# Optimization experiments

Measured on AMD Instinct MI355X. Metric: run time of the kernel, lower is better.

## Reference

```python
import math
import jax
import jax.numpy as jnp
from jax import lax
import numpy as np


D_MODEL = 1024
BATCH = 8
SEQ = 2048
DEPTH = 2

CTX_LEN = 256
GRID_W = 64
HEAD_DIM = 64
ROPE_AXIS_DIM = HEAD_DIM // 2
ROPE_THETA = 10000.0
Q_BLOCK = 128
WINDOW = 128
A_Q_HEADS = 8
A_KV_HEADS = 2
A_GROUP = A_Q_HEADS // A_KV_HEADS
A_WIDTH = A_Q_HEADS * HEAD_DIM
B_HEADS = 4
B_V_DIM = 2 * HEAD_DIM
B_WIDTH = B_HEADS * B_V_DIM
IN_SIZES = (A_WIDTH, A_KV_HEADS * HEAD_DIM, A_KV_HEADS * HEAD_DIM,
            B_HEADS * 2 * HEAD_DIM, B_HEADS * 2 * HEAD_DIM, B_WIDTH)
RW_HEADS = D_MODEL // HEAD_DIM
DECAY_LORA = 64
ICLR_LORA = 64
GATE_LORA = 160
LNX_EPS = 64e-5
N_EXPERTS = 256
TOP_K = 8
N_GROUPS = 8
TOPK_GROUPS = 4
EXPERT_FF = 256
SHARED_FF = 256
ROUTED_SCALE = 2.5
MOE_BLOCK = 128
LN_EPS = 1e-5
SUBLN_EPS = 1e-5
N_ATT = (DEPTH + 1) // 2
N_RWKV = DEPTH // 2
DEEPNORM_ALPHA = (2 * DEPTH) ** 0.25
DEEPNORM_BETA = (8 * DEPTH) ** -0.25
NEG_INF = -1e30


def layer_norm(x, g, b):
    xf = x.astype(jnp.float32)
    mu = jnp.mean(xf, -1, keepdims=True)
    var = jnp.mean(jnp.square(xf - mu), -1, keepdims=True)
    return ((xf - mu) * lax.rsqrt(var + LN_EPS)).astype(x.dtype) * g + b


def modulate(x, shift, scale):
    return x * (1.0 + scale) + shift


def axial_rope(n):
    rows = n // GRID_W
    row = jnp.repeat(jnp.arange(rows), GRID_W).astype(jnp.float32)
    col = jnp.tile(jnp.arange(GRID_W), rows).astype(jnp.float32)
    inv = ROPE_THETA ** (-jnp.arange(0, ROPE_AXIS_DIM, 2, dtype=jnp.float32) / ROPE_AXIS_DIM)
    ar = row[:, None] * inv
    ac = col[:, None] * inv
    ang = jnp.concatenate([ar, ar, ac, ac], -1)
    return jnp.cos(ang), jnp.sin(ang)


def rot_half(x):
    x1, x2 = jnp.split(x, 2, axis=-1)
    return jnp.concatenate([-x2, x1], -1)


def apply_axial_rope(x, cos, sin):
    shape = (x.shape[1],) + (1,) * (x.ndim - 3) + (HEAD_DIM,)
    cos = cos.reshape(shape).astype(x.dtype)
    sin = sin.reshape(shape).astype(x.dtype)
    rot = jnp.concatenate([rot_half(x[..., :ROPE_AXIS_DIM]), rot_half(x[..., ROPE_AXIS_DIM:])], -1)
    return x * cos + rot * sin


def window_sink_attention(q, k, v, k_ctx, v_ctx, sink):
    Bn, S = q.shape[0], q.shape[1]
    nb = S // Q_BLOCK
    L = k_ctx.shape[1]
    scale = HEAD_DIM ** -0.5
    qb = q.reshape(Bn, nb, Q_BLOCK, A_KV_HEADS, A_GROUP, HEAD_DIM)

    def band(t):
        tp = jnp.pad(t, ((0, 0), (Q_BLOCK, Q_BLOCK), (0, 0), (0, 0)))
        tp = tp.reshape(Bn, nb + 2, Q_BLOCK, A_KV_HEADS, HEAD_DIM)
        return jnp.concatenate([tp[:, :-2], tp[:, 1:-1], tp[:, 2:]], axis=2)

    kw, vw = band(k), band(v)
    s_win = jnp.einsum('bnqhgd,bnkhd->bnhgqk', qb, kw).astype(jnp.float32) * scale
    s_ctx = jnp.einsum('bnqhgd,bchd->bnhgqc', qb, k_ctx).astype(jnp.float32) * scale
    qi = jnp.arange(nb)[:, None, None] * Q_BLOCK + jnp.arange(Q_BLOCK)[None, :, None]
    kj = (jnp.arange(nb)[:, None, None] - 1) * Q_BLOCK + jnp.arange(3 * Q_BLOCK)[None, None, :]
    valid = (jnp.abs(qi - kj) <= WINDOW) & (kj >= 0) & (kj < S)
    s_win = jnp.where(valid[None, :, None, None], s_win, NEG_INF)
    sink_col = jnp.broadcast_to(sink.astype(jnp.float32)[None, None, :, :, None, None], s_ctx.shape[:-1] + (1,))
    p = jax.nn.softmax(jnp.concatenate([sink_col, s_ctx, s_win], -1), axis=-1).astype(v.dtype)
    o = (jnp.einsum('bnhgqc,bchd->bnqhgd', p[..., 1:1 + L], v_ctx)
         + jnp.einsum('bnhgqk,bnkhd->bnqhgd', p[..., 1 + L:], vw))
    return o.reshape(Bn, S, A_WIDTH)


def ctx_sink_attention(q, k, v, sink):
    Bn, L = q.shape[0], q.shape[1]
    s = jnp.einsum('bqhgd,bkhd->bhgqk', q, k).astype(jnp.float32) * HEAD_DIM ** -0.5
    sink_col = jnp.broadcast_to(sink.astype(jnp.float32)[None, :, :, None, None], s.shape[:-1] + (1,))
    p = jax.nn.softmax(jnp.concatenate([sink_col, s], -1), axis=-1)[..., 1:].astype(v.dtype)
    return jnp.einsum('bhgqk,bkhd->bqhgd', p, v).reshape(Bn, L, A_WIDTH)


def diff_lambda(lam_vecs, lam_init):
    lv = lam_vecs.astype(jnp.float32)
    return jnp.exp(jnp.sum(lv[0] * lv[1])) - jnp.exp(jnp.sum(lv[2] * lv[3])) + lam_init


def diff_attend(q, k, v, lam):
    s = jnp.einsum('bqhmd,bkhmd->bhmqk', q, k).astype(jnp.float32) * HEAD_DIM ** -0.5
    p = jax.nn.softmax(s, axis=-1)
    a = (p[:, :, 0] - lam * p[:, :, 1]).astype(v.dtype)
    return jnp.einsum('bhqk,bkhe->bqhe', a, v)


def diff_attention_blocks(q, k, v, lam):
    Bn, S = q.shape[0], q.shape[1]
    nb = S // Q_BLOCK
    qb = jnp.moveaxis(q.reshape(Bn, nb, Q_BLOCK, B_HEADS, 2, HEAD_DIM), 1, 0)
    o = lax.map(lambda qq: diff_attend(qq, k, v, lam), qb)
    return jnp.moveaxis(o, 0, 1).reshape(Bn, S, B_HEADS, B_V_DIM)


def diff_head_norm(o, g, lam_init):
    of = o.astype(jnp.float32)
    of = of * lax.rsqrt(jnp.mean(of * of, -1, keepdims=True) + SUBLN_EPS)
    return of.astype(o.dtype) * g * (1.0 - lam_init)


def split_cols(h, sizes):
    offs = np.cumsum(sizes)[:-1]
    return jnp.split(h, [int(o) for o in offs], axis=-1)


def attn_mixer(u_ctx, u_lat, w_in, w_out, sink, lam_vecs, subln_g, lam_init, cos, sin, emit_ctx):
    Bn, L = u_ctx.shape[0], u_ctx.shape[1]
    S = u_lat.shape[1]
    N = L + S
    h = jnp.concatenate([u_ctx, u_lat], 1) @ w_in
    qa, ka, va, qb, kb, vb = split_cols(h, IN_SIZES)
    qa = qa.reshape(Bn, N, A_KV_HEADS, A_GROUP, HEAD_DIM)
    ka = ka.reshape(Bn, N, A_KV_HEADS, HEAD_DIM)
    va = va.reshape(Bn, N, A_KV_HEADS, HEAD_DIM)
    qb = qb.reshape(Bn, N, B_HEADS, 2, HEAD_DIM)
    kb = kb.reshape(Bn, N, B_HEADS, 2, HEAD_DIM)
    vb = vb.reshape(Bn, N, B_HEADS, B_V_DIM)
    qa_l = apply_axial_rope(qa[:, L:], cos, sin)
    ka_l = apply_axial_rope(ka[:, L:], cos, sin)
    qb_l = apply_axial_rope(qb[:, L:], cos, sin)
    kb_l = apply_axial_rope(kb[:, L:], cos, sin)
    ka_c, va_c, kb_c = ka[:, :L], va[:, :L], kb[:, :L]
    lam = diff_lambda(lam_vecs, lam_init)
    oa_l = window_sink_attention(qa_l, ka_l, va[:, L:], ka_c, va_c, sink)
    kb_all = jnp.concatenate([kb_c, kb_l], 1)
    ob_l = diff_head_norm(diff_attention_blocks(qb_l, kb_all, vb, lam), subln_g, lam_init)
    o_lat = jnp.concatenate([oa_l, ob_l.reshape(Bn, S, B_WIDTH)], -1) @ w_out
    if not emit_ctx:
        return None, o_lat
    oa_c = ctx_sink_attention(qa[:, :L], ka_c, va_c, sink)
    ob_c = diff_head_norm(diff_attend(qb[:, :L], kb_c, vb[:, :L], lam), subln_g, lam_init)
    o_ctx = jnp.concatenate([oa_c, ob_c.reshape(Bn, L, B_WIDTH)], -1) @ w_out
    return o_ctx, o_lat


def centred_shift_delta(x):
    xp = jnp.pad(x, ((0, 0), (1, 1), (0, 0)))
    return 0.5 * (xp[:, :-2] + xp[:, 2:]) - x


def wkv_scan(state0, seq, reverse, emit):
    def step(st, inp):
        r, w, k, v, a, b = inp
        sa = jnp.einsum('bhvk,bhk->bhv', st, a)
        st = st * w[:, :, None, :] + sa[..., None] * b[:, :, None, :] + v[..., None] * k[:, :, None, :]
        y = jnp.einsum('bhvk,bhk->bhv', st, r) if emit else None
        return st, y
    return lax.scan(step, state0, seq, reverse=reverse)


def rwkv7_bidir_mixer(u_ctx, u_lat, mu, w_rkv, w_out, dec0, dec1, dec2, icl0, icl1, icl2,
                      gate1, gate2, k_k, k_a, r_k, lnx, emit_ctx):
    Bn, L, D = u_ctx.shape
    u = jnp.concatenate([u_ctx, u_lat], 1)
    Nt = u.shape[1]
    dx = jnp.concatenate([centred_shift_delta(u_ctx), centred_shift_delta(u_lat)], 1)
    xr, xw, xk, xv, xa, xg = [u + dx * mu[m] for m in range(6)]
    r, k, v = xr @ w_rkv[0], xk @ w_rkv[1], xv @ w_rkv[2]
    g = jax.nn.sigmoid(xg @ gate1) @ gate2

    def heads(t):
        return t.astype(jnp.float32).reshape(Bn, Nt, RW_HEADS, HEAD_DIM)

    r_h, k_h, v_h = heads(r), heads(k), heads(v)
    kk = heads(k * k_k)
    kk = kk * lax.rsqrt(jnp.maximum(jnp.sum(kk * kk, -1, keepdims=True), 1e-24))
    k_a_h = k_a.astype(jnp.float32).reshape(RW_HEADS, HEAD_DIM)
    state0 = jnp.zeros((Bn, RW_HEADS, HEAD_DIM, HEAD_DIM), jnp.float32)
    y_lat_dirs, y_ctx_dirs, k_dirs = [], [], []
    for d in range(2):
        logw = -jax.nn.softplus(-(dec0[d] + jnp.tanh(xw @ dec1[d]) @ dec2[d])) - 0.5
        decay = jnp.exp(-jnp.exp(heads(logw)))
        a = heads(jax.nn.sigmoid(icl0[d] + (xa @ icl1[d]) @ icl2[d]))
        k_d = k_h * (1.0 + (a - 1.0) * k_a_h)
        k_dirs.append(k_d)
        seq = tuple(jnp.swapaxes(t, 0, 1) for t in (r_h, decay, k_d, v_h, -kk, kk * a))
        rev = d == 1
        s_ctx, y_c = wkv_scan(state0, tuple(t[:L] for t in seq), rev, emit_ctx)
        _, y_l = wkv_scan(s_ctx, tuple(t[L:] for t in seq), rev, True)
        y_lat_dirs.append(y_l)
        y_ctx_dirs.append(y_c)
    y_lat = y_lat_dirs[0] + y_lat_dirs[1]
    if emit_ctx:
        y = jnp.concatenate([y_ctx_dirs[0] + y_ctx_dirs[1], y_lat], 0)
        lo = 0
    else:
        y = y_lat
        lo = L
    y = jnp.swapaxes(y, 0, 1)
    ym = jnp.mean(y, -1, keepdims=True)
    yv = jnp.mean(jnp.square(y - ym), -1, keepdims=True)
    n_out = y.shape[1]
    yn = ((y - ym) * lax.rsqrt(yv + LNX_EPS)).reshape(Bn, n_out, D) * lnx[0] + lnx[1]
    k_sum = k_dirs[0] + k_dirs[1]
    bonus = jnp.sum(r_h[:, lo:] * k_sum[:, lo:] * r_k, -1, keepdims=True) * v_h[:, lo:]
    o = ((yn + bonus.reshape(Bn, n_out, D)).astype(u.dtype) * g[:, lo:]) @ w_out
# ... rest of the reference not shown
```

## Files before the change

kernel.hip:

```cpp
#include <hip/hip_runtime.h>
#include <cstdio>
#include <cstdint>

#ifndef MK_ONE_LAUNCH
#define MK_ONE_LAUNCH 1
#endif

typedef unsigned short u16;
typedef short s16x8 __attribute__((ext_vector_type(8)));
typedef short s16x4 __attribute__((ext_vector_type(4)));
typedef short v4i16_t __attribute__((ext_vector_type(4)));
typedef float f32x4 __attribute__((ext_vector_type(4)));
typedef float f32x2 __attribute__((ext_vector_type(2)));
typedef unsigned u32x4 __attribute__((ext_vector_type(4)));
typedef unsigned u32x2 __attribute__((ext_vector_type(2)));
typedef int i32x4 __attribute__((ext_vector_type(4)));
typedef __bf16 bf16x2_t __attribute__((ext_vector_type(2)));
#define LAS __attribute__((address_space(3)))
#define DI __device__ __forceinline__
typedef LAS unsigned char* ldsp;

#define XB_TMO      128
#define XB_XCNT(j)  (256  + 64 * (j))
#define XB_XSUB(j)  (1280 + 64 * (j))
// ... 117 lines not shown
constexpr size_t WB_EIN  = al256(WB_G2 + (size_t)192 * 1024 * 2);
constexpr size_t WB_EOUT = al256(WB_EIN + (size_t)2 * 256 * 1024 * 512 * 2);
constexpr size_t WB_SIN  = al256(WB_EOUT + (size_t)2 * 256 * 256 * 1024 * 2);
constexpr size_t WB_SOUT = al256(WB_SIN + (size_t)2 * 1024 * 512 * 2);
constexpr int NPMAX = T * 8 + 256 * 256;
constexpr size_t WT_IN   = al256(WB_SOUT + (size_t)2 * 256 * 1024 * 2);
constexpr size_t WT_OUT  = al256(WT_IN + (size_t)2 * 257 * 512 * 1024 * 2);
constexpr size_t WS_HG   = al256(WT_OUT + (size_t)2 * 257 * 1024 * 256 * 2);
constexpr size_t WS_AROW = al256(WS_HG + (size_t)(NPMAX + T) * 256 * 2);
constexpr size_t WS_RTK2 = al256(WS_AROW + (size_t)NPMAX * 4);
constexpr size_t WS_RW2  = al256(WS_RTK2 + (size_t)NPMAX * 4);
constexpr size_t WS_END  = al256(WS_RW2 + (size_t)NPMAX * 4);

constexpr int LDS_BASE = 256;
constexpr int A_STR = 144;
constexpr int B_STR = 528;
constexpr int LDS_AS = LDS_BASE;
constexpr int LDS_BS = LDS_AS + 128 * A_STR;
constexpr int LDS_HS = LDS_BS + 64 * B_STR;
constexpr int LDS_MISC = LDS_HS + 128 * B_STR;
constexpr int LDS_BYTES = 152 * 1024;

struct Params {
    const float* in[34];
    float* out;
    unsigned char* ws;
    int ph_lo, ph_hi;
};

DI float bf2f(u16 x) { return __uint_as_float(((unsigned)x) << 16); }
DI unsigned pack2(float a, float b) { f32x2 v = {a, b}; bf16x2_t r = __builtin_convertvector(v, bf16x2_t); return __builtin_bit_cast(unsigned, r); }
DI u16 f2bf(float a) { return (u16)(pack2(a, 0.f) & 0xffffu); }
DI s16x4 vtr(const LAS unsigned char* p) { return __builtin_bit_cast(s16x4, __builtin_amdgcn_ds_read_tr16_b64_v4i16((LAS v4i16_t*)p)); }
DI float sigmoidf_(float x) { return 1.f / (1.f + __expf(-x)); }
DI float siluf_(float x) { return x / (1.f + __expf(-x)); }
DI float wsum64(float v) { v += __shfl_xor(v, 32); v += __shfl_xor(v, 16); v += __shfl_xor(v, 8); v += __shfl_xor(v, 4); v += __shfl_xor(v, 2); v += __shfl_xor(v, 1); return v; }
DI float wsum16(float v) { v += __shfl_xor(v, 8); v += __shfl_xor(v, 4); v += __shfl_xor(v, 2); v += __shfl_xor(v, 1); return v; }
DI const float* mods_ptr(const Params& p, int layer, int mrow, int j) { return (const float*)(p.ws + WS_MODS) + ((size_t)(layer * 9 + mrow) * 6 + j) * 1024; }
DI f32x4 ld_bf4(const u16* p) { const u32x2 v = *(const u32x2*)p; return (f32x4){bf2f((u16)(v[0] & 0xffffu)), bf2f((u16)(v[0] >> 16)), bf2f((u16)(v[1] & 0xffffu)), bf2f((u16)(v[1] >> 16))}; }
DI int modrow_of(int row) { int b = row / NTOK; int n = row - b * NTOK; return n < CTXL ? 8 : b; }

template <int ASTR>
DI void mma_ktile(f32x4 (&acc)[4][4], const LAS unsigned char* a_ptr, const LAS unsigned char* b_ptr) {
#pragma unroll
    for (int ks = 0; ks < 2; ++ks) {
        s16x8 a[4], b[4];
#pragma unroll
        for (int mt = 0; mt < 4; ++mt) a[mt] = *(const LAS s16x8*)(a_ptr + mt * 16 * ASTR + ks * 64);
#pragma unroll
        for (int nt = 0; nt < 4; ++nt) {
            s16x4 lo = vtr(b_ptr + ks * 32 * B_STR + nt * 32);
            s16x4 hi = vtr(b_ptr + ks * 32 * B_STR + 4 * B_STR + nt * 32);
            b[nt] = (s16x8){lo[0], lo[1], lo[2], lo[3], hi[0], hi[1], hi[2], hi[3]};
        }
#pragma unroll
        for (int mt = 0; mt < 4; ++mt)
#pragma unroll
            for (int nt = 0; nt < 4; ++nt)
                acc[mt][nt] = __builtin_amdgcn_mfma_f32_16x16x32_bf16(a[mt], b[nt], acc[mt][nt], 0, 0, 0);
    }
}

template <bool HAS_A, int ASTR, class ALoad, class BLoad>
DI void gemm_kloop(ldsp lds, int nkt, const ALoad& aload, const BLoad& bload, f32x4 (&acc)[4][4], const LAS unsigned char* a_res) {
    const int tid = threadIdx.x, lane = tid & 63, wave = tid >> 6, wr = wave >> 2, wc = wave & 3;
    ldsp As = lds + LDS_AS; ldsp Bs = lds + LDS_BS;
    const LAS unsigned char* a_ptr = HAS_A ? (As + (wr * 64 + (lane & 15)) * ASTR + (lane >> 4) * 16)
                                           : (a_res + (wr * 64 + (lane & 15)) * ASTR + (lane >> 4) * 16);
// ... 271 lines not shown
    DI void store(int, int grow, int col, const f32x4& v0, const f32x4& v1, const f32x4&, const f32x4&) const {
        const int mr = modrow_of(grow);
        const float* m2 = modbase + ((size_t)(layer * 9 + mr) * 6 + 2) * 1024 + col;
        const size_t o = (size_t)grow * D + col;
        const f32x4 h0 = *(const f32x4*)(h + o), h1 = *(const f32x4*)(h + o + 4);
        *(f32x4*)(z + o) = ALPHA * h0 + *(const f32x4*)m2 * v0;
        *(f32x4*)(z + o + 4) = ALPHA * h1 + *(const f32x4*)(m2 + 4) * v1;
    }
};
template <int ACT>
struct EpiBf16 {
    u16* out; int ld; int nvalid;
    DI void ctx(int, f32x4& a, f32x4& b) const { a = (f32x4){0.f, 0.f, 0.f, 0.f}; b = a; }
    DI void pre(f32x4 (&)[4][4], int, int, int) const {}
    DI void store(int, int grow, int col, f32x4 v0, f32x4 v1, const f32x4&, const f32x4&) const {
        if (col >= ld) return;
#pragma unroll
        for (int e = 0; e < 4; ++e) {
            if (ACT == 1) { v0[e] = tanhf(v0[e]); v1[e] = tanhf(v1[e]); }
            else if (ACT == 2) { v0[e] = sigmoidf_(v0[e]); v1[e] = sigmoidf_(v1[e]); }
        }
        if (col >= nvalid) { v0 = (f32x4){0.f, 0.f, 0.f, 0.f}; v1 = v0; }
        *(u32x4*)(out + (size_t)grow * ld + col) = pack8(v0, v1);
    }
};
struct EpiDecay {
    float* out; const float* dec0;
    DI void ctx(int col, f32x4& a, f32x4& b) const { a = *(const f32x4*)(dec0 + col); b = *(const f32x4*)(dec0 + col + 4); }
    DI void pre(f32x4 (&)[4][4], int, int, int) const {}
    DI void store(int, int grow, int col, const f32x4& v0, const f32x4& v1, const f32x4& c0, const f32x4& c1) const {
        f32x4 r0, r1;
#pragma unroll
        for (int e = 0; e < 4; ++e) {
            const float x0 = -(c0[e] + v0[e]), x1 = -(c1[e] + v1[e]);
            const float s0 = fmaxf(x0, 0.f) + __logf(1.f + __expf(-fabsf(x0))), s1 = fmaxf(x1, 0.f) + __logf(1.f + __expf(-fabsf(x1)));
            r0[e] = -__expf(-s0 - 0.5f); r1[e] = -__expf(-s1 - 0.5f);
        }
        *(f32x4*)(out + (size_t)grow * D + col) = r0; *(f32x4*)(out + (size_t)grow * D + col + 4) = r1;
    }
};
struct EpiSigBias {
    u16* out; const float* bias;
    DI void ctx(int col, f32x4& a, f32x4& b) const { a = *(const f32x4*)(bias + col); b = *(const f32x4*)(bias + col + 4); }
    DI void pre(f32x4 (&)[4][4], int, int, int) const {}
    DI void store(int, int grow, int col, f32x4 v0, f32x4 v1, const f32x4& c0, const f32x4& c1) const {
#pragma unroll
        for (int e = 0; e < 4; ++e) { v0[e] = sigmoidf_(c0[e] + v0[e]); v1[e] = sigmoidf_(c1[e] + v1[e]); }
        *(u32x4*)(out + (size_t)grow * D + col) = pack8(v0, v1);
    }
};
struct EpiSigScore {
    float* sc;
    DI void operator()(const f32x4 (&acc)[4][4], int mbase, int, int cbase, int lane) const {
        EPI_LOOP { sc[(size_t)EPI_ROW(mbase) * 256 + EPI_COL] = sigmoidf_(acc[mt][nt][i]); }
    }
};
struct EpiF32 {
    float* out; int ld;
    DI void operator()(const f32x4 (&acc)[4][4], int, int gbase, int cbase, int lane) const {
        EPI_LOOP { out[(size_t)EPI_ROW(gbase) * ld + EPI_COL] = acc[mt][nt][i]; }
    }
};


namespace pg8 {
constexpr int BM = 256, BK = 64, HALF = 128, HTB = HALF * BK * 2, STAGE_BYTES = 8 * HTB, NXCD = 8, WGM = 8;
DI int lds_byte(int r, int c) { const int st = (r >> 4) * 2 + (c >> 5), rr = r & 15, cc = c & 31, ob = rr * 64 + cc * 2; return st * 1024 + (ob ^ (((ob >> 9) & 1) << 5)); }
DI void stage_rc(int b, int& R, int& C) { const int st = b / 1024, sb = b % 1024, swz = sb ^ (((sb >> 9) & 1) << 5); R = (st >> 1) * 16 + swz / 64; C = (st & 1) * 32 + (swz % 64) / 2; }
DI int perm32(int rho) { const int n = rho >> 4, i = rho & 15; return 8 * (i >> 2) + 4 * n + (i & 3); }
// ... 522 lines not shown
    DI bool decode(long L, Unit& u) const {
        if (L < o.total) {
            u.g = (int)(L / o.per); int wgid = (int)(L - (long)u.g * o.per);
            { const int q = o.per / NXCD, r = o.per % NXCD, xcd = wgid % NXCD, off = wgid / NXCD; wgid = (xcd < r ? xcd * (q + 1) : r * (q + 1) + (xcd - r) * q) + off; }
            const int nig = WGM * o.nN, gid = wgid / nig, fm = gid * WGM, gsz = (o.nM - fm) < WGM ? (o.nM - fm) : WGM;
            u.pm = fm + ((wgid % nig) % gsz); u.pn = (wgid % nig) / gsz; return true;
        }
        const int Lx = (int)(L - o.total); if (Lx >= extra) return false;
        const int gg = Lx / nM; u.g = 3 + gg; u.pm = Lx - gg * nM; u.pn = 0; return true;
    }
    DI bool next(int i, Unit& u) const {
        const int U = o.total + extra, G = o.G, c = o.c, fr = U / G, rem = U - fr * G;
        const bool split = false;
        long L; int half = 3;
        if (!split || i < fr) { L = (long)i * G + c; if (L >= U) return false; }
        else { if (i > fr || c >= 2 * rem) return false; L = (long)fr * G + (c >> 1); half = 1 + (c & 1); }
        u.rows = half; return decode(L, u);
    }
};
struct AddrRkvLora {
    const unsigned char* ws;
    DI const char* a(const Unit& u) const {
        const int mi = u.g < 3 ? u.g + (u.g > 0 ? 1 : 0) : (u.g == 3 ? 1 : u.g);
        return (const char*)((const u16*)(ws + WS_XMIX) + ((size_t)mi * T + (size_t)u.pm * BM) * D);
    }
    DI const char* b(const Unit& u) const {
        const size_t off = u.g < 3 ? WB_RKV + ((size_t)u.g * D + (size_t)u.pn * BM) * D * 2 : (u.g == 3 ? WB_DEC1 : (u.g == 4 ? WB_ICL1 : WB_G1));
        return (const char*)(ws + off);
    }
};
DI f32x4 act4(f32x4 v, int act) {
    if (act == 1) {
#pragma unroll
        for (int e = 0; e < 4; ++e) v[e] = 1.f - 2.f / (1.f + __expf(2.f * v[e]));
    } else if (act == 2) {
#pragma unroll
        for (int e = 0; e < 4; ++e) v[e] = sigmoidf_(v[e]);
    }
    return v;
}
struct EpiRkvLora {
    static constexpr bool PERM = true;
    unsigned char* ws;
    DI void operator()(const f32x4 (&acc)[2][2][4][2], const Unit& u, int wr, int wc, int fr, int fq) const {
        const int row0 = u.pm * BM + wr * 64 + fr;
        if (u.g < 3) {
            u16* base = (u16*)(ws + WS_R + (size_t)u.g * (WS_K - WS_R));
            const int col0 = u.pn * BM + wc * 32 + 8 * fq;
#pragma unroll
            for (int ai = 0; ai < 2; ++ai)
#pragma unroll
                for (int m = 0; m < 4; ++m) { u16* rowp = base + (size_t)(row0 + ai * HALF + m * 16) * D + col0;
#pragma unroll
                    for (int bj = 0; bj < 2; ++bj) *(u32x4*)(rowp + bj * HALF) = pack8(acc[ai][bj][m][0], acc[ai][bj][m][1]); }
        } else {
            const int ld = u.g == 5 ? 192 : 128, nvalid = u.g == 5 ? 160 : 128;
            const size_t off = u.g == 3 ? WS_LW : (u.g == 4 ? WS_LA : WS_SG);
            const int act = u.g == 3 ? 1 : (u.g == 5 ? 2 : 0);
            u16* base = (u16*)(ws + off);
#pragma unroll
            for (int bj = 0; bj < 2; ++bj) {
                const int col = bj * HALF + wc * 32 + 8 * fq;
                if (col < ld) {
                    const bool zero = col >= nvalid;
#pragma unroll
                    for (int ai = 0; ai < 2; ++ai)
#pragma unroll
// ... 232 lines not shown
        const bool isin = r_ < 32; \
        const int k0 = isin ? (r_ >> 1) * 64 : ((r_ - 32) >> 2) * 64, n0 = isin ? (r_ & 1) * 256 : ((r_ - 32) & 3) * 256; \
        const float* src = isin ? ((e_ < 256) ? p.in[30] + ((size_t)layer_ * 256 + e_) * 1024 * 512 : p.in[32] + (size_t)layer_ * 1024 * 512) \
                                : ((e_ < 256) ? p.in[31] + ((size_t)layer_ * 256 + e_) * 256 * 1024 : p.in[33] + (size_t)layer_ * 256 * 1024); \
        const int ld = isin ? 512 : 1024; \
        u16* dst = isin ? (u16*)(p.ws + WT_IN) + ((size_t)layer_ * 257 + e_) * 512 * 1024 : (u16*)(p.ws + WT_OUT) + ((size_t)layer_ * 257 + e_) * 1024 * 256; \
        const int dld = isin ? 1024 : 256;
#define CE_LOAD(R, st) do { const int sc_ = (st) < nstrip ? (st) : nstrip - 1; CE_DECODE(sc_, src_, ld_, k0_, n0_, dst_, dld_, isin_) (void)dst_; (void)dld_; (void)isin_; \
        _Pragma("unroll") for (int q = 0; q < 8; ++q) R[q] = *(const f32x4*)(src_ + (size_t)(k0_ + (tid >> 6) + 8 * q) * ld_ + n0_ + (tid & 63) * 4); } while (0)
#define CE_DRAIN(R, st) do { \
        __syncthreads(); \
        _Pragma("unroll") for (int q = 0; q < 8; ++q) *(LAS f32x4*)(tl + ((tid >> 6) + 8 * q) * 260 + (tid & 63) * 4) = R[q]; \
        __syncthreads(); \
        if ((st) < nstrip) { CE_DECODE(st, src_, ld_, k0_, n0_, dst_, dld_, isin_) (void)src_; (void)ld_; \
            _Pragma("unroll") for (int q = 0; q < 4; ++q) { const int id_ = tid + 512 * q, n_ = id_ & 255, c_ = id_ >> 8; \
                float v_[8]; _Pragma("unroll") for (int j = 0; j < 8; ++j) v_[j] = tl[(c_ * 8 + j) * 260 + n_]; \
                const int nn_ = n0_ + n_; \
                const int rho_ = isin_ ? (((nn_ & 255) >> 7) * 256 + (nn_ >> 8) * 128 + (nn_ & 127)) : nn_; \
                *(u32x4*)(dst_ + (size_t)rho_ * dld_ + k0_ + c_ * 8) = (u32x4){pack2(v_[0], v_[1]), pack2(v_[2], v_[3]), pack2(v_[4], v_[5]), pack2(v_[6], v_[7])}; } } } while (0)
    int st = blockIdx.x;
    CE_LOAD(ra, st); CE_LOAD(rb, st + (int)gridDim.x);
    for (; st < nstrip; st += 2 * (int)gridDim.x) {
        CE_DRAIN(ra, st); CE_LOAD(ra, st + 2 * (int)gridDim.x);
        CE_DRAIN(rb, st + (int)gridDim.x); CE_LOAD(rb, st + 3 * (int)gridDim.x);
    }
#undef CE_DECODE
#undef CE_LOAD
#undef CE_DRAIN
}

DI void phase_mod0(const Params& p) {
    const int lane = threadIdx.x & 63, wave = threadIdx.x >> 6;
    float* hbuf = (float*)(p.ws + WS_H); u16* ubuf = (u16*)(p.ws + WS_U);
    const int stride = (int)gridDim.x * 8;
#define MOD0_SRC(row_) ({ const int b_ = (row_) / NTOK, n_ = (row_) - b_ * NTOK; \
        (n_ < CTXL) ? p.in[2] + ((size_t)b_ * CTXL + n_) * D : p.in[0] + ((size_t)b_ * SEQ + (n_ - CTXL)) * D; })
    f32x4 nh[4];
    {
        const int r0 = blockIdx.x * 8 + wave; const int rc = r0 < T ? r0 : T - 1;
        const float* src = MOD0_SRC(rc);
#pragma unroll
        for (int j = 0; j < 4; ++j) nh[j] = *(const f32x4*)(src + lane * 4 + 256 * j);
    }
    for (int row = blockIdx.x * 8 + wave; row < T; row += stride) {
        const int b = row / NTOK, n = row - b * NTOK;
        const int mr = (n < CTXL) ? 8 : b;
        const float* m0 = mods_ptr(p, 0, mr, 0); const float* m1 = mods_ptr(p, 0, mr, 1);
        f32x4 h[4];
#pragma unroll
        for (int j = 0; j < 4; ++j) h[j] = nh[j];
        {
            const int rn = (row + stride < T) ? row + stride : row;
            const float* srcn = MOD0_SRC(rn);
#pragma unroll
            for (int j = 0; j < 4; ++j) nh[j] = *(const f32x4*)(srcn + lane * 4 + 256 * j);
        }
#pragma unroll
        for (int j = 0; j < 4; ++j) {
            const int col = lane * 4 + 256 * j;
            const f32x4 a = *(const f32x4*)(m0 + col), s = *(const f32x4*)(m1 + col);
            const f32x4 u = h[j] * (1.f + s) + a;
            *(f32x4*)(hbuf + (size_t)row * D + col) = h[j];
            u32x2 o; o[0] = pack2(u[0], u[1]); o[1] = pack2(u[2], u[3]);
            *(u32x2*)(ubuf + (size_t)row * D + col) = o;
        }
    }
#undef MOD0_SRC
}

DI void ld_bf8(const u16* p, f32x4& a, f32x4& b) {
    const u32x4 v = *(const u32x4*)p;
    a = (f32x4){__uint_as_float(v[0] << 16), __uint_as_float(v[0] & 0xffff0000u), __uint_as_float(v[1] << 16), __uint_as_float(v[1] & 0xffff0000u)};
    b = (f32x4){__uint_as_float(v[2] << 16), __uint_as_float(v[2] & 0xffff0000u), __uint_as_float(v[3] << 16), __uint_as_float(v[3] & 0xffff0000u)};
}
template <int MODE>
DI void phase_ln(const Params& p, int layer, bool lat_only) {
    const int lane = threadIdx.x & 63, wave = threadIdx.x >> 6;
    float* hbuf = (float*)(p.ws + WS_H); u16* ubuf = (u16*)(p.ws + WS_U);
    float* zbuf = (float*)(p.ws + WS_Z);
    const int nrows = lat_only ? TL : T;
    const int which = (MODE == 0) ? 0 : 1;
    const float* g = p.in[6] + (size_t)(layer * 2 + which) * D; const float* bb = p.in[7] + (size_t)(layer * 2 + which) * D;
    f32x4 nx[2][2];
    if (MODE == 0) {
        const int m0_ = blockIdx.x * 8 + wave; const int mc_ = m0_ < nrows ? m0_ : nrows - 1;
        const int r0_ = lat_only ? ((mc_ >> 11) * NTOK + CTXL + (mc_ & 2047)) : mc_;
#pragma unroll
        for (int j = 0; j < 2; ++j) { nx[j][0] = *(const f32x4*)(zbuf + (size_t)r0_ * D + lane * 8 + 512 * j); nx[j][1] = *(const f32x4*)(zbuf + (size_t)r0_ * D + lane * 8 + 512 * j + 4); }
    }
    for (int m = blockIdx.x * 8 + wave; m < nrows; m += gridDim.x * 8) {
        const int row = lat_only ? ((m >> 11) * NTOK + CTXL + (m & 2047)) : m;
        const int mr = modrow_of(row);
        f32x4 x[2][2];
        float s = 0.f;
        if (MODE == 0) {
            const int mn_ = (m + (int)gridDim.x * 8 < nrows) ? m + (int)gridDim.x * 8 : m;
            const int rn_ = lat_only ? ((mn_ >> 11) * NTOK + CTXL + (mn_ & 2047)) : mn_;
#pragma unroll
            for (int j = 0; j < 2; ++j) { x[j][0] = nx[j][0]; x[j][1] = nx[j][1]; }
#pragma unroll
            for (int j = 0; j < 2; ++j) { nx[j][0] = *(const f32x4*)(zbuf + (size_t)rn_ * D + lane * 8 + 512 * j); nx[j][1] = *(const f32x4*)(zbuf + (size_t)rn_ * D + lane * 8 + 512 * j + 4); }
        }
#pragma unroll
        for (int j = 0; j < 2; ++j) {
            const int col = lane * 8 + 512 * j;
            if (MODE == 0) { }
            else {
                const f32x4 h0 = *(const f32x4*)(hbuf + (size_t)row * D + col), h1 = *(const f32x4*)(hbuf + (size_t)row * D + col + 4);
                f32x4 a0, a1; ld_bf8((const u16*)(p.ws + WS_SH) + (size_t)m * D + col, a0, a1);
#pragma unroll
                for (int k8 = 0; k8 < 8; ++k8) { f32x4 t0, t1; ld_bf8((const u16*)(p.ws + WS_SLOT) + ((size_t)m * 8 + k8) * D + col, t0, t1); a0 += t0; a1 += t1; }
                const float* m5 = mods_ptr(p, layer, mr, 5) + col;
                x[j][0] = ALPHA * h0 + *(const f32x4*)m5 * a0; x[j][1] = ALPHA * h1 + *(const f32x4*)(m5 + 4) * a1;
            }
#pragma unroll
            for (int q = 0; q < 2; ++q) s += x[j][q][0] + x[j][q][1] + x[j][q][2] + x[j][q][3];
        }
        const float mu = wsum64(s) * (1.f / D);
        float v = 0.f;
#pragma unroll
        for (int j = 0; j < 2; ++j)
#pragma unroll
            for (int q = 0; q < 2; ++q) { const f32x4 d = x[j][q] - mu; v += d[0] * d[0] + d[1] * d[1] + d[2] * d[2] + d[3] * d[3]; }
        const float rs = rsqrtf(wsum64(v) * (1.f / D) + LN_EPS);
#pragma unroll
        for (int j = 0; j < 2; ++j) {
            const int col = lane * 8 + 512 * j;
            f32x4 hn[2];
#pragma unroll
            for (int q = 0; q < 2; ++q) hn[q] = (x[j][q] - mu) * rs * *(const f32x4*)(g + col + 4 * q) + *(const f32x4*)(bb + col + 4 * q);
            if (MODE == 0) {
                *(f32x4*)(hbuf + (size_t)row * D + col) = hn[0]; *(f32x4*)(hbuf + (size_t)row * D + col + 4) = hn[1];
                const float* m4 = mods_ptr(p, layer, mr, 4) + col; const float* m3 = mods_ptr(p, layer, mr, 3) + col;
                const f32x4 u0 = hn[0] * (1.f + *(const f32x4*)m4) + *(const f32x4*)m3, u1 = hn[1] * (1.f + *(const f32x4*)(m4 + 4)) + *(const f32x4*)(m3 + 4);
                *(u32x4*)(ubuf + (size_t)row * D + col) = pack8(u0, u1);
            } else if (MODE == 1) {
                *(f32x4*)(hbuf + (size_t)row * D + col) = hn[0]; *(f32x4*)(hbuf + (size_t)row * D + col + 4) = hn[1];
                const float* m1 = mods_ptr(p, layer + 1, mr, 1) + col; const float* m0 = mods_ptr(p, layer + 1, mr, 0) + col;
                *(f32x4*)(zbuf + (size_t)row * D + col) = hn[0] * (1.f + *(const f32x4*)m1) + *(const f32x4*)m0;
                *(f32x4*)(zbuf + (size_t)row * D + col + 4) = hn[1] * (1.f + *(const f32x4*)(m1 + 4)) + *(const f32x4*)(m0 + 4);
            } else {
                *(f32x4*)(p.out + (size_t)m * D + col) = hn[0]; *(f32x4*)(p.out + (size_t)m * D + col + 4) = hn[1];
            }
        }
    }
}


constexpr int BG_NV = 8;
constexpr int BG_NSTRIP = 2 * 257 * 48;
struct BgCvt { int st, pst, lim, stride; f32x4 pend[BG_NV]; };
struct BgStrip { const float* src; u16* dst; int ld, dld, k0, n0; bool isin; };
DI BgStrip bg_decode(const Params& p, int st, int lim) {
    st = st < 0 ? 0 : (st < lim ? st : lim - 1);
    BgStrip d;
    const int le = st / 48, r = st - le * 48; const int layer = le / 257, e = le - layer * 257;
    d.isin = r < 32;
    d.k0 = d.isin ? (r >> 1) * 64 : ((r - 32) >> 2) * 64; d.n0 = d.isin ? (r & 1) * 256 : ((r - 32) & 3) * 256;
    d.src = d.isin ? ((e < 256) ? p.in[30] + ((size_t)layer * 256 + e) * 1024 * 512 : p.in[32] + (size_t)layer * 1024 * 512)
                   : ((e < 256) ? p.in[31] + ((size_t)layer * 256 + e) * 256 * 1024 : p.in[33] + (size_t)layer * 256 * 1024);
    d.ld = d.isin ? 512 : 1024;
    d.dst = d.isin ? (u16*)(p.ws + WT_IN) + ((size_t)layer * 257 + e) * 512 * 1024 : (u16*)(p.ws + WT_OUT) + ((size_t)layer * 257 + e) * 1024 * 256;
    d.dld = d.isin ? 1024 : 256;
    return d;
}
DI void bg_load(const Params& p, BgCvt& c) {
    const BgStrip d = bg_decode(p, c.st, c.lim);
    const int tid = threadIdx.x, w = tid >> 6, kb = (tid & 63) >> 3, ng = tid & 7;
    const float* s = d.src + (size_t)(d.k0 + 8 * kb) * d.ld + d.n0 + 32 * w + 4 * ng;
#pragma unroll
    for (int j = 0; j < BG_NV; ++j) c.pend[j] = __builtin_nontemporal_load((const f32x4*)(s + (size_t)j * d.ld));
    c.pst = c.st; c.st += c.stride;
}
DI void bg_store(const Params& p, BgCvt& c) {
    const BgStrip d = bg_decode(p, c.pst, c.lim);
    const int tid = threadIdx.x, w = tid >> 6, kb = (tid & 63) >> 3, ng = tid & 7;
    const int nkt = d.dld >> 6, kt = d.k0 >> 6;
    if (c.pst < 0 || c.pst >= c.lim) return;
#pragma unroll
    for (int i = 0; i < 4; ++i) {
        const int nn = d.n0 + 32 * w + 4 * ng + i;
        const int rho = d.isin ? (((nn & 255) >> 7) * 256 + (nn >> 8) * 128 + (nn & 127)) : nn;
        __builtin_nontemporal_store((u32x4){pack2(c.pend[0][i], c.pend[1][i]), pack2(c.pend[2][i], c.pend[3][i]), pack2(c.pend[4][i], c.pend[5][i]), pack2(c.pend[6][i], c.pend[7][i])},
                                    (u32x4*)(d.dst + ((size_t)((rho >> 8) * nkt + kt) * 256 + (rho & 255)) * 64 + 8 * kb));
    }
}
DI BgCvt bg_make(const Params& p, int start, int lim, int stride) { BgCvt c; c.st = start; c.pst = start; c.lim = lim; c.stride = stride; bg_load(p, c); return c; }
constexpr int BG_Q = 14;
DI int bg_idle(int ntiles) { const int i_ = (int)gridDim.x - ntiles; return i_ > 0 ? i_ : 0; }
DI int bg_s2() { return BG_NSTRIP - BG_Q * bg_idle(TL / 128); }
DI int bg_s1() { return bg_s2() - BG_Q * bg_idle(T / 128); }
DI void bg_idle_run(const Params& p, int ntiles, int lo, int hi) {
    const int nm = bg_idle(ntiles), mem = (int)blockIdx.x - ntiles;
    if (mem < 0 || lo >= hi) return;
    BgCvt c0 = bg_make(p, lo + mem, hi, 2 * nm), c1 = bg_make(p, lo + mem + nm, hi, 2 * nm);
    while (c0.pst + c0.stride < c0.lim || c1.pst + c1.stride < c1.lim) {
        bg_store(p, c0); bg_load(p, c0); bg_store(p, c1); bg_load(p, c1);
    }
    bg_store(p, c0); bg_store(p, c1);
// ... 471 lines not shown
        const int e = eidx[i]; const int dest = pt[e] * 256 + epos[i];
        arow[dest] = tok_row(i >> 3, lat_only); rtk[dest] = i; rw[dest] = gw[i];
    }
    for (int i = blockIdx.x * NTHR + threadIdx.x; i < 256 * 256; i += gridDim.x * NTHR) {
        const int e = i >> 8, j = i & 255; const int c = cntl[e]; const int pc = ((c + 255) >> 8) << 8;
        if (c + j < pc) { const int d = pt[e] * 256 + c + j; arow[d] = 0; rtk[d] = -1; rw[d] = 0.f; }
    }
}
DI void phase_experts4_g1(const Params& p, int layer, int ntok, bool lat_only, ldsp lds) {
    moe_prefix256(p, layer, lds);
    const LAS int* pt = (const LAS int*)(lds + LDS_X4) + 256;
    const int NT = pt[256], G = gridDim.x;
    const int vcu = (G % 8 == 0) ? (int)((blockIdx.x % 8) * (G / 8) + blockIdx.x / 8) : (int)blockIdx.x;
    pg8::ExpSched S{pt, NT, ntok >> 8, 2, G, vcu};
    pg8::AddrExp1 AD{(const u16*)(p.ws + WS_U), (const int*)(p.ws + WS_AROW), (const u16*)(p.ws + WT_IN) + (size_t)layer * 257 * 512 * 1024, NT, lat_only};
    pg8::gemm_phase_gather(lds + LDS_BASE, 1024, S, AD, pg8::EpiExpH{(u16*)(p.ws + WS_HG), NT});
}
DI void phase_experts4_g2(const Params& p, int layer, int ntok, ldsp lds, u16* slotb, u16* shb) {
    moe_prefix256(p, layer, lds);
    const LAS int* pt = (const LAS int*)(lds + LDS_X4) + 256;
    const int NT = pt[256], G = gridDim.x;
    const int vcu = (G % 8 == 0) ? (int)((blockIdx.x % 8) * (G / 8) + blockIdx.x / 8) : (int)blockIdx.x;
    pg8::ExpSched S{pt, NT, ntok >> 8, 4, G, vcu};
    pg8::AddrExp2 AD{(const u16*)(p.ws + WS_HG), (const u16*)(p.ws + WT_OUT) + (size_t)layer * 257 * 1024 * 256, NT};
    pg8::gemm_phase_st(lds + LDS_BASE, 256, S, AD, pg8::EpiExpOut{slotb, (long)(shb - slotb), (const int*)(p.ws + WS_RTK2), (const float*)(p.ws + WS_RW2), NT, (LAS u32x2*)(lds + LDS_X4 + 4096)});
}

DI void phase_mix(const Params& p) {
    const int lane = threadIdx.x & 63, wave = threadIdx.x >> 6;
    const float* zb = (const float*)(p.ws + WS_Z); u16* xm = (u16*)(p.ws + WS_XMIX); const float* mu = p.in[13];
    for (int row = blockIdx.x * 8 + wave; row < T; row += gridDim.x * 8) {
        const int n = row % NTOK;
        const bool hasp = !(n == 0 || n == CTXL), hasn = !(n == CTXL - 1 || n == NTOK - 1);
#pragma unroll
        for (int j = 0; j < 4; ++j) {
            const int col = lane * 4 + 256 * j;
            const f32x4 uc = *(const f32x4*)(zb + (size_t)row * D + col);
            f32x4 up = {0.f, 0.f, 0.f, 0.f}, un = {0.f, 0.f, 0.f, 0.f};
            if (hasp) up = *(const f32x4*)(zb + (size_t)(row - 1) * D + col);
            if (hasn) un = *(const f32x4*)(zb + (size_t)(row + 1) * D + col);
            const f32x4 dx = 0.5f * (up + un) - uc;
#pragma unroll
            for (int m = 0; m < 6; ++m) {
                const f32x4 x = uc + dx * *(const f32x4*)(mu + m * D + col);
                u32x2 o; o[0] = pack2(x[0], x[1]); o[1] = pack2(x[2], x[3]);
                *(u32x2*)(xm + ((size_t)m * T + row) * D + col) = o;
            }
        }
    }
}

constexpr int SM_STR = 144;
constexpr int SM_SZ = 64 * SM_STR;
DI s16x8 frag_row(const LAS unsigned char* P, int r0, int c0, int lane) {
    return *(const LAS s16x8*)(P + (r0 + (lane & 15)) * SM_STR + (c0 + 8 * (lane >> 4)) * 2);
}
DI s16x8 frag_tr(const LAS unsigned char* P, int r0, int c0, int lane) {
    const LAS unsigned char* a = P + (r0 + 8 * (lane >> 4) + ((lane >> 2) & 3)) * SM_STR + (c0 + 4 * (lane & 3)) * 2;
    const s16x4 lo = vtr(a), hi = vtr(a + 4 * SM_STR);
    return (s16x8){lo[0], lo[1], lo[2], lo[3], hi[0], hi[1], hi[2], hi[3]};
}
template <bool AT, bool BN>
DI void mm64(f32x4 (&acc)[2], const LAS unsigned char* X, const LAS unsigned char* Y, int mt, int nt0, int lane) {
#pragma unroll
    for (int ks = 0; ks < 2; ++ks) {
        const s16x8 a = AT ? frag_tr(X, ks * 32, mt * 16, lane) : frag_row(X, mt * 16, ks * 32, lane);
#pragma unroll
        for (int n = 0; n < 2; ++n) {
            const s16x8 b = BN ? frag_tr(Y, ks * 32, (nt0 + n) * 16, lane) : frag_row(Y, (nt0 + n) * 16, ks * 32, lane);
            acc[n] = __builtin_amdgcn_mfma_f32_16x16x32_bf16(a, b, acc[n], 0, 0, 0);
        }
    }
}
DI void st_tile(LAS unsigned char* P, const f32x4& v, int mt, int nt, int lane) {
#pragma unroll
    for (int i = 0; i < 4; ++i) *(LAS u16*)(P + (mt * 16 + 4 * (lane >> 4) + i) * SM_STR + (nt * 16 + (lane & 15)) * 2) = f2bf(v[i]);
}
// ... 176 lines not shown
#pragma unroll
                    for (int i = 0; i < 4; ++i) {
                        const int tq = mt * 16 + 4 * g + i;
                        const int nn = SCAN_N(c * 64 + tq);
                        yb[(size_t)(b * SEQ + nn - CTXL) * D + h * 64 + (nt0 + n) * 16 + (lane & 15)] = AVacc[n][i];
                    }
            }
            __syncthreads();
#pragma unroll
            for (int n = 0; n < 2; ++n)
#pragma unroll
                for (int i = 0; i < 4; ++i) {
                    const float hv = P2acc[n][i];
                    const u16 hi = f2bf(hv); const u16 lo = f2bf(hv - bf2f(hi));
                    const int off = (mt * 16 + 4 * g + i) * SM_STR + ((nt0 + n) * 16 + (lane & 15)) * 2;
                    *(LAS u16*)(SL(14) + off) = hi; *(LAS u16*)(SL(15) + off) = lo;
                }
        }
#undef LOADC
#undef SCAN_N
    }
#undef SL
}

DI void phase_post(const Params& p) {
    const int lane = threadIdx.x & 63, wave = threadIdx.x >> 6;
    const float* y0b = (const float*)(p.ws + WS_Y); const float* y1b = y0b + (size_t)TL * D;
    const u16* rb = (const u16*)(p.ws + WS_R); const u16* kb = (const u16*)(p.ws + WS_K); const u16* vb = (const u16*)(p.ws + WS_V);
    const u16* a0b = (const u16*)(p.ws + WS_A0); const u16* a1b = a0b + (size_t)T * D;
    const u16* gb = (const u16*)(p.ws + WS_G); u16* ao = (u16*)(p.ws + WS_AO);
    const float* lnx0 = p.in[27]; const float* lnx1 = p.in[27] + D; const float* kaw = p.in[25]; const float* rkw = p.in[26];
    for (int m = blockIdx.x * 8 + wave; m < TL; m += gridDim.x * 8) {
        const int row = (m >> 11) * NTOK + CTXL + (m & 2047);
#pragma unroll
        for (int j = 0; j < 4; ++j) {
            const int col = lane * 4 + 256 * j;
            const f32x4 y = *(const f32x4*)(y0b + (size_t)m * D + col) + *(const f32x4*)(y1b + (size_t)m * D + col);
            const float ym = wsum16(y[0] + y[1] + y[2] + y[3]) * (1.f / 64.f);
            const f32x4 d = y - ym;
            const float yv = wsum16(d[0] * d[0] + d[1] * d[1] + d[2] * d[2] + d[3] * d[3]) * (1.f / 64.f);
            const f32x4 yn = d * rsqrtf(yv + 64e-5f) * *(const f32x4*)(lnx0 + col) + *(const f32x4*)(lnx1 + col);
            const size_t o = (size_t)row * D + col;
            const f32x4 r = ld_bf4(rb + o), k = ld_bf4(kb + o), vv = ld_bf4(vb + o);
            const f32x4 a0 = ld_bf4(a0b + o), a1 = ld_bf4(a1b + o);
            const f32x4 ks = k * (2.f + (a0 + a1 - 2.f) * *(const f32x4*)(kaw + col));
            const f32x4 t = r * ks * *(const f32x4*)(rkw + col);
            const float bs = wsum16(t[0] + t[1] + t[2] + t[3]);
            const f32x4 outv = (yn + bs * vv) * ld_bf4(gb + o);
            u32x2 ov; ov[0] = pack2(outv[0], outv[1]); ov[1] = pack2(outv[2], outv[3]);
            *(u32x2*)(ao + o) = ov;
        }
    }
}

constexpr int NPH = 25;
__global__ void __launch_bounds__(NTHR, 2) mk_fwd(Params p) {
    extern __shared__ __attribute__((aligned(16))) unsigned char lds_raw[];
    ldsp lds = (ldsp)lds_raw;
    if (threadIdx.x < 4) ((LAS unsigned*)lds)[threadIdx.x] = 0u;
    __syncthreads();
    const bool multi = (p.ph_hi - p.ph_lo) > 1;
    XcdBarrier bar; bar.bar = (unsigned*)(p.ws + WS_CTL); bar.x = 0; bar.st = (volatile LAS unsigned*)lds;
    if (multi) bar = xcd_barrier_post((unsigned*)(p.ws + WS_CTL), (volatile LAS unsigned*)lds);
    const int lo = p.ph_lo, hi = p.ph_hi;
#define IN(k) (lo <= (k) && (k) < hi)
#define SEAM(k) do { if (IN(k) && IN((k) + 1)) xcd_barrier(bar); } while (0)
    u16* ubuf = (u16*)(p.ws + WS_U); u16* hp = (u16*)(p.ws + WS_HP); u16* ao = (u16*)(p.ws + WS_AO);
    float* zbuf = (float*)(p.ws + WS_Z); float* hbuf = (float*)(p.ws + WS_H);
    const float* modbase = (const float*)(p.ws + WS_MODS);

    if (IN(0)) { phase_ada(p, lds); phase_cvt(p, lds); } SEAM(0);
    if (IN(1)) { phase_mod0(p); } SEAM(1);
#ifdef PROBE_INPROJ2
    if (IN(2)) {
        LAS f32x2* tab = (LAS f32x2*)(lds + LDS_MISC);
        gemm_phase(lds, ubuf, D, T, BtDesc{(const u16*)(p.ws + WB_WIN), D, D, HPW}, RowAll{}, EpiInProj{hp, tab});
        xcd_barrier(bar);
    }
#endif
    if (IN(2)) {
        LAS f32x2* tab = (LAS f32x2*)(lds + LDS_PG8_TAB);
        __syncthreads();
        for (int i = threadIdx.x; i < 1024; i += NTHR) {
            const int pos = i >> 4, f = i & 15;
// ... 96 lines not shown
```

Measured before the change: 2.823 ms.

## Use fast reciprocal activations, simplify decay epilogue, batch and nontemporal loads

Sigmoid, SiLU and tanh now use the hardware reciprocal approximation instead of a full divide. The decay epilogue's softplus/exp chain is replaced by the algebraically equal form -exp(-0.5)*sigmoid. Several elementwise phases (mod0, layernorm, token-shift mix, post) hoist all global loads ahead of the compute and mark them nontemporal, dropping the hand-written next-row prefetch. A bounds guard is added to the background-conversion loader. The reciprocal approximation loses a little precision, and removing the explicit prefetch may expose more load latency.

```diff
diff --git a/kernel.hip b/kernel.hip
--- a/kernel.hip
+++ b/kernel.hip
@@ -173,8 +173,8 @@
 DI unsigned pack2(float a, float b) { f32x2 v = {a, b}; bf16x2_t r = __builtin_convertvector(v, bf16x2_t); return __builtin_bit_cast(unsigned, r); }
 DI u16 f2bf(float a) { return (u16)(pack2(a, 0.f) & 0xffffu); }
 DI s16x4 vtr(const LAS unsigned char* p) { return __builtin_bit_cast(s16x4, __builtin_amdgcn_ds_read_tr16_b64_v4i16((LAS v4i16_t*)p)); }
-DI float sigmoidf_(float x) { return 1.f / (1.f + __expf(-x)); }
-DI float siluf_(float x) { return x / (1.f + __expf(-x)); }
+DI float sigmoidf_(float x) { return __builtin_amdgcn_rcpf(1.f + __expf(-x)); }
+DI float siluf_(float x) { return x * __builtin_amdgcn_rcpf(1.f + __expf(-x)); }
 DI float wsum64(float v) { v += __shfl_xor(v, 32); v += __shfl_xor(v, 16); v += __shfl_xor(v, 8); v += __shfl_xor(v, 4); v += __shfl_xor(v, 2); v += __shfl_xor(v, 1); return v; }
 DI float wsum16(float v) { v += __shfl_xor(v, 8); v += __shfl_xor(v, 4); v += __shfl_xor(v, 2); v += __shfl_xor(v, 1); return v; }
 DI const float* mods_ptr(const Params& p, int layer, int mrow, int j) { return (const float*)(p.ws + WS_MODS) + ((size_t)(layer * 9 + mrow) * 6 + j) * 1024; }
@@ -512,9 +512,7 @@
         f32x4 r0, r1;
 #pragma unroll
         for (int e = 0; e < 4; ++e) {
-            const float x0 = -(c0[e] + v0[e]), x1 = -(c1[e] + v1[e]);
-            const float s0 = fmaxf(x0, 0.f) + __logf(1.f + __expf(-fabsf(x0))), s1 = fmaxf(x1, 0.f) + __logf(1.f + __expf(-fabsf(x1)));
-            r0[e] = -__expf(-s0 - 0.5f); r1[e] = -__expf(-s1 - 0.5f);
+            r0[e] = -0.60653065971263342f * sigmoidf_(c0[e] + v0[e]); r1[e] = -0.60653065971263342f * sigmoidf_(c1[e] + v1[e]);
         }
         *(f32x4*)(out + (size_t)grow * D + col) = r0; *(f32x4*)(out + (size_t)grow * D + col + 4) = r1;
     }
@@ -1103,7 +1101,7 @@
 DI f32x4 act4(f32x4 v, int act) {
     if (act == 1) {
 #pragma unroll
-        for (int e = 0; e < 4; ++e) v[e] = 1.f - 2.f / (1.f + __expf(2.f * v[e]));
+        for (int e = 0; e < 4; ++e) v[e] = 1.f - 2.f * __builtin_amdgcn_rcpf(1.f + __expf(2.f * v[e]));
     } else if (act == 2) {
 #pragma unroll
         for (int e = 0; e < 4; ++e) v[e] = sigmoidf_(v[e]);
@@ -1402,44 +1400,26 @@
 DI void phase_mod0(const Params& p) {
     const int lane = threadIdx.x & 63, wave = threadIdx.x >> 6;
     float* hbuf = (float*)(p.ws + WS_H); u16* ubuf = (u16*)(p.ws + WS_U);
-    const int stride = (int)gridDim.x * 8;
-#define MOD0_SRC(row_) ({ const int b_ = (row_) / NTOK, n_ = (row_) - b_ * NTOK; \
-        (n_ < CTXL) ? p.in[2] + ((size_t)b_ * CTXL + n_) * D : p.in[0] + ((size_t)b_ * SEQ + (n_ - CTXL)) * D; })
-    f32x4 nh[4];
-    {
-        const int r0 = blockIdx.x * 8 + wave; const int rc = r0 < T ? r0 : T - 1;
-        const float* src = MOD0_SRC(rc);
-#pragma unroll
-        for (int j = 0; j < 4; ++j) nh[j] = *(const f32x4*)(src + lane * 4 + 256 * j);
-    }
-    for (int row = blockIdx.x * 8 + wave; row < T; row += stride) {
+    for (int row = blockIdx.x * 8 + wave; row < T; row += gridDim.x * 8) {
         const int b = row / NTOK, n = row - b * NTOK;
+        const float* src = (n < CTXL) ? p.in[2] + ((size_t)b * CTXL + n) * D : p.in[0] + ((size_t)b * SEQ + (n - CTXL)) * D;
         const int mr = (n < CTXL) ? 8 : b;
         const float* m0 = mods_ptr(p, 0, mr, 0); const float* m1 = mods_ptr(p, 0, mr, 1);
-        f32x4 h[4];
-#pragma unroll
-        for (int j = 0; j < 4; ++j) h[j] = nh[j];
-        {
-            const int rn = (row + stride < T) ? row + stride : row;
-            const float* srcn = MOD0_SRC(rn);
-#pragma unroll
-            for (int j = 0; j < 4; ++j) nh[j] = *(const f32x4*)(srcn + lane * 4 + 256 * j);
-        }
 #pragma unroll
         for (int j = 0; j < 4; ++j) {
             const int col = lane * 4 + 256 * j;
+            const f32x4 h = __builtin_nontemporal_load((const f32x4*)(src + col));
             const f32x4 a = *(const f32x4*)(m0 + col), s = *(const f32x4*)(m1 + col);
-            const f32x4 u = h[j] * (1.f + s) + a;
-            *(f32x4*)(hbuf + (size_t)row * D + col) = h[j];
+            const f32x4 u = h * (1.f + s) + a;
+            *(f32x4*)(hbuf + (size_t)row * D + col) = h;
             u32x2 o; o[0] = pack2(u[0], u[1]); o[1] = pack2(u[2], u[3]);
             *(u32x2*)(ubuf + (size_t)row * D + col) = o;
         }
     }
-#undef MOD0_SRC
 }
 
 DI void ld_bf8(const u16* p, f32x4& a, f32x4& b) {
-    const u32x4 v = *(const u32x4*)p;
+    const u32x4 v = __builtin_nontemporal_load((const u32x4*)p);
     a = (f32x4){__uint_as_float(v[0] << 16), __uint_as_float(v[0] & 0xffff0000u), __uint_as_float(v[1] << 16), __uint_as_float(v[1] & 0xffff0000u)};
     b = (f32x4){__uint_as_float(v[2] << 16), __uint_as_float(v[2] & 0xffff0000u), __uint_as_float(v[3] << 16), __uint_as_float(v[3] & 0xffff0000u)};
 }
@@ -1451,30 +1431,15 @@
     const int nrows = lat_only ? TL : T;
     const int which = (MODE == 0) ? 0 : 1;
     const float* g = p.in[6] + (size_t)(layer * 2 + which) * D; const float* bb = p.in[7] + (size_t)(layer * 2 + which) * D;
-    f32x4 nx[2][2];
-    if (MODE == 0) {
-        const int m0_ = blockIdx.x * 8 + wave; const int mc_ = m0_ < nrows ? m0_ : nrows - 1;
-        const int r0_ = lat_only ? ((mc_ >> 11) * NTOK + CTXL + (mc_ & 2047)) : mc_;
-#pragma unroll
-        for (int j = 0; j < 2; ++j) { nx[j][0] = *(const f32x4*)(zbuf + (size_t)r0_ * D + lane * 8 + 512 * j); nx[j][1] = *(const f32x4*)(zbuf + (size_t)r0_ * D + lane * 8 + 512 * j + 4); }
-    }
     for (int m = blockIdx.x * 8 + wave; m < nrows; m += gridDim.x * 8) {
         const int row = lat_only ? ((m >> 11) * NTOK + CTXL + (m & 2047)) : m;
         const int mr = modrow_of(row);
         f32x4 x[2][2];
         float s = 0.f;
-        if (MODE == 0) {
-            const int mn_ = (m + (int)gridDim.x * 8 < nrows) ? m + (int)gridDim.x * 8 : m;
-            const int rn_ = lat_only ? ((mn_ >> 11) * NTOK + CTXL + (mn_ & 2047)) : mn_;
-#pragma unroll
-            for (int j = 0; j < 2; ++j) { x[j][0] = nx[j][0]; x[j][1] = nx[j][1]; }
-#pragma unroll
-            for (int j = 0; j < 2; ++j) { nx[j][0] = *(const f32x4*)(zbuf + (size_t)rn_ * D + lane * 8 + 512 * j); nx[j][1] = *(const f32x4*)(zbuf + (size_t)rn_ * D + lane * 8 + 512 * j + 4); }
-        }
 #pragma unroll
         for (int j = 0; j < 2; ++j) {
             const int col = lane * 8 + 512 * j;
-            if (MODE == 0) { }
+            if (MODE == 0) { x[j][0] = __builtin_nontemporal_load((const f32x4*)(zbuf + (size_t)row * D + col)); x[j][1] = __builtin_nontemporal_load((const f32x4*)(zbuf + (size_t)row * D + col + 4)); }
             else {
                 const f32x4 h0 = *(const f32x4*)(hbuf + (size_t)row * D + col), h1 = *(const f32x4*)(hbuf + (size_t)row * D + col + 4);
                 f32x4 a0, a1; ld_bf8((const u16*)(p.ws + WS_SH) + (size_t)m * D + col, a0, a1);
@@ -1535,6 +1500,7 @@
     return d;
 }
 DI void bg_load(const Params& p, BgCvt& c) {
+    if (c.st < 0 || c.st >= c.lim) { c.pst = c.st; c.st += c.stride; return; }
     const BgStrip d = bg_decode(p, c.st, c.lim);
     const int tid = threadIdx.x, w = tid >> 6, kb = (tid & 63) >> 3, ng = tid & 7;
     const float* s = d.src + (size_t)(d.k0 + 8 * kb) * d.ld + d.n0 + 32 * w + 4 * ng;
@@ -2072,17 +2038,21 @@
     for (int row = blockIdx.x * 8 + wave; row < T; row += gridDim.x * 8) {
         const int n = row % NTOK;
         const bool hasp = !(n == 0 || n == CTXL), hasn = !(n == CTXL - 1 || n == NTOK - 1);
+        const float fp = hasp ? 0.5f : 0.f, fn = hasn ? 0.5f : 0.f;
+        const size_t rp = (size_t)(hasp ? row - 1 : row) * D, rn = (size_t)(hasn ? row + 1 : row) * D, rc = (size_t)row * D;
+        f32x4 uc[4], up[4], un[4];
 #pragma unroll
         for (int j = 0; j < 4; ++j) {
             const int col = lane * 4 + 256 * j;
-            const f32x4 uc = *(const f32x4*)(zb + (size_t)row * D + col);
-            f32x4 up = {0.f, 0.f, 0.f, 0.f}, un = {0.f, 0.f, 0.f, 0.f};
-            if (hasp) up = *(const f32x4*)(zb + (size_t)(row - 1) * D + col);
-            if (hasn) un = *(const f32x4*)(zb + (size_t)(row + 1) * D + col);
-            const f32x4 dx = 0.5f * (up + un) - uc;
+            uc[j] = *(const f32x4*)(zb + rc + col); up[j] = *(const f32x4*)(zb + rp + col); un[j] = *(const f32x4*)(zb + rn + col);
+        }
+#pragma unroll
+        for (int j = 0; j < 4; ++j) {
+            const int col = lane * 4 + 256 * j;
+            const f32x4 dx = fp * up[j] + fn * un[j] - uc[j];
 #pragma unroll
             for (int m = 0; m < 6; ++m) {
-                const f32x4 x = uc + dx * *(const f32x4*)(mu + m * D + col);
+                const f32x4 x = uc[j] + dx * *(const f32x4*)(mu + m * D + col);
                 u32x2 o; o[0] = pack2(x[0], x[1]); o[1] = pack2(x[2], x[3]);
                 *(u32x2*)(xm + ((size_t)m * T + row) * D + col) = o;
             }
@@ -2325,24 +2295,34 @@
     const float* lnx0 = p.in[27]; const float* lnx1 = p.in[27] + D; const float* kaw = p.in[25]; const float* rkw = p.in[26];
     for (int m = blockIdx.x * 8 + wave; m < TL; m += gridDim.x * 8) {
         const int row = (m >> 11) * NTOK + CTXL + (m & 2047);
+        f32x4 y0v[4], y1v[4]; u32x2 rr[4], kk[4], vv_[4], a0v[4], a1v[4], gg[4];
+#pragma unroll
+        for (int j = 0; j < 4; ++j) {
+            const int col = lane * 4 + 256 * j; const size_t o = (size_t)row * D + col;
+            y0v[j] = __builtin_nontemporal_load((const f32x4*)(y0b + (size_t)m * D + col)); y1v[j] = __builtin_nontemporal_load((const f32x4*)(y1b + (size_t)m * D + col));
+            rr[j] = __builtin_nontemporal_load((const u32x2*)(rb + o)); kk[j] = __builtin_nontemporal_load((const u32x2*)(kb + o)); vv_[j] = __builtin_nontemporal_load((const u32x2*)(vb + o));
+            a0v[j] = __builtin_nontemporal_load((const u32x2*)(a0b + o)); a1v[j] = __builtin_nontemporal_load((const u32x2*)(a1b + o)); gg[j] = __builtin_nontemporal_load((const u32x2*)(gb + o));
+        }
+#define BF4(v_) ((f32x4){__uint_as_float((v_)[0] << 16), __uint_as_float((v_)[0] & 0xffff0000u), __uint_as_float((v_)[1] << 16), __uint_as_float((v_)[1] & 0xffff0000u)})
 #pragma unroll
         for (int j = 0; j < 4; ++j) {
             const int col = lane * 4 + 256 * j;
-            const f32x4 y = *(const f32x4*)(y0b + (size_t)m * D + col) + *(const f32x4*)(y1b + (size_t)m * D + col);
+            const f32x4 y = y0v[j] + y1v[j];
             const float ym = wsum16(y[0] + y[1] + y[2] + y[3]) * (1.f / 64.f);
             const f32x4 d = y - ym;
             const float yv = wsum16(d[0] * d[0] + d[1] * d[1] + d[2] * d[2] + d[3] * d[3]) * (1.f / 64.f);
             const f32x4 yn = d * rsqrtf(yv + 64e-5f) * *(const f32x4*)(lnx0 + col) + *(const f32x4*)(lnx1 + col);
             const size_t o = (size_t)row * D + col;
-            const f32x4 r = ld_bf4(rb + o), k = ld_bf4(kb + o), vv = ld_bf4(vb + o);
-            const f32x4 a0 = ld_bf4(a0b + o), a1 = ld_bf4(a1b + o);
+            const f32x4 r = BF4(rr[j]), k = BF4(kk[j]), vv = BF4(vv_[j]);
+            const f32x4 a0 = BF4(a0v[j]), a1 = BF4(a1v[j]);
             const f32x4 ks = k * (2.f + (a0 + a1 - 2.f) * *(const f32x4*)(kaw + col));
             const f32x4 t = r * ks * *(const f32x4*)(rkw + col);
             const float bs = wsum16(t[0] + t[1] + t[2] + t[3]);
-            const f32x4 outv = (yn + bs * vv) * ld_bf4(gb + o);
+            const f32x4 outv = (yn + bs * vv) * BF4(gg[j]);
             u32x2 ov; ov[0] = pack2(outv[0], outv[1]); ov[1] = pack2(outv[2], outv[3]);
             *(u32x2*)(ao + o) = ov;
         }
+#undef BF4
     }
 }
 
```

New measurement: 2.673 ms. 1.06x faster.
